# Optimization experiments

Hardware: AMD Instinct MI355X
Metric: run time of the kernel (lower is better)

Reference implementation:

```python
"""Hybrid diffusion / flow-matching backbone: DEPTH layers with parallel head groups.

Each layer applies an adaLN-modulated RMSNorm, then ONE combined input projection whose
columns are split among three token mixers running side by side on the same normalised input:
  A) differential attention (6 heads, 2-D axial rotary),
  B) chunked spatial-gating MLP (gMLP style, 4 channel groups, 128-position chunks, bidirectional),
  C) multi-head latent attention (6 heads, low-rank q / kv compression, decoupled 2-D rotary key).
Head-group outputs are concatenated and sent through ONE output projection, gated residual add,
then an adaLN-modulated RMSNorm + squared-ReLU MLP, gated residual add.
Context tokens are an un-noised prefix through the same weights, modulated by c_ctx; they read
only context, latent tokens read context + latent in one softmax. Final RMSNorm on the latent stream.

Inputs: x (BATCH, SEQ, D_MODEL), c (BATCH, D_MODEL), ctx (BATCH, CTX_LEN, D_MODEL), c_ctx (D_MODEL,),
plus per-layer parameters stacked on a leading DEPTH axis.
Output: (BATCH, SEQ, D_MODEL) latent stream.
"""
import math
import jax, jax.numpy as jnp
from jax import lax
import numpy as np

D_MODEL = 2048
BATCH = 4
SEQ = 2048
DEPTH = 2

CTX_LEN = 256
GRID_W = 64
Q_BLOCK = 128
EPS = 1e-6
ROPE_THETA = 10000.0

DA_HEADS = 6
DA_QK_DIM = 64
DA_V_DIM = 2 * DA_QK_DIM
DA_WIDTH = DA_HEADS * DA_V_DIM
DA_QK_COLS = DA_HEADS * 2 * DA_QK_DIM
DA_SCALE = DA_QK_DIM ** -0.5

GM_GROUPS = 4
GM_CH = 128
GM_CHUNK = 128
GM_WIDTH = GM_GROUPS * GM_CH

MLA_HEADS = 6
MLA_Q_RANK = 512
MLA_KV_RANK = 512
MLA_NOPE = 128
MLA_ROPE = 64
MLA_V = 128
MLA_WIDTH = MLA_HEADS * MLA_V
MLA_SCALE = (MLA_NOPE + MLA_ROPE) ** -0.5

ROT_DIM = 64
MIX_WIDTH = DA_WIDTH + GM_WIDTH + MLA_WIDTH
IN_SIZES = (DA_QK_COLS, DA_QK_COLS, DA_WIDTH, GM_WIDTH, GM_WIDTH, MLA_Q_RANK, MLA_KV_RANK, MLA_ROPE)
IN_COLS = sum(IN_SIZES)
D_FF = 4 * D_MODEL


def rms_norm(x, g):
    xf = x.astype(jnp.float32)
    y = xf * lax.rsqrt(jnp.mean(xf * xf, axis=-1, keepdims=True) + EPS)
    return (y * g.astype(jnp.float32)).astype(x.dtype)


def modulate(h, shift, scale):
    return h * (1.0 + scale) + shift


def axial_rope_tables(rows):
    row = jnp.repeat(jnp.arange(rows, dtype=jnp.float32), GRID_W)
    col = jnp.tile(jnp.arange(GRID_W, dtype=jnp.float32), rows)
    n_f = ROT_DIM // 4
    inv = ROPE_THETA ** (-jnp.arange(n_f, dtype=jnp.float32) / n_f)
    ang = jnp.concatenate([row[:, None] * inv, col[:, None] * inv], axis=-1)
    return jnp.cos(ang), jnp.sin(ang)


def apply_rope(x, cos, sin):
    extra = x.ndim - 3
    cs = cos.reshape(cos.shape[:1] + (1,) * extra + cos.shape[1:]).astype(x.dtype)
    sn = sin.reshape(sin.shape[:1] + (1,) * extra + sin.shape[1:]).astype(x.dtype)
    xp = x.reshape(x.shape[:-1] + (x.shape[-1] // 2, 2))
    x0, x1 = xp[..., 0], xp[..., 1]
    return jnp.stack([x0 * cs - x1 * sn, x0 * sn + x1 * cs], axis=-1).reshape(x.shape)


def split_in(z):
    offs = [int(o) for o in np.cumsum(IN_SIZES)[:-1]]
    return jnp.split(z, offs, axis=-1)


def over_query_blocks(fn, *qs):
    b, n = qs[0].shape[:2]
    nb = n // Q_BLOCK
    blocks = tuple(jnp.moveaxis(q.reshape((b, nb, Q_BLOCK) + q.shape[2:]), 1, 0) for q in qs)
    out = lax.map(lambda blk: fn(*blk), blocks)
    out = jnp.moveaxis(out, 0, 1)
    return out.reshape((b, n) + out.shape[3:])


def diff_attention(q, k, v, lam, scale):
    s = jnp.einsum('bqhcd,bkhcd->bhcqk', q, k).astype(jnp.float32) * scale
    p = jax.nn.softmax(s, axis=-1)
    w = p[:, :, 0] - lam * p[:, :, 1]
    return jnp.einsum('bhqk,bkhd->bqhd', w.astype(v.dtype), v)


def mla_attention(q_nope, q_rope, k_nope, k_rope, v, scale):
    s = (jnp.einsum('bqhd,bkhd->bhqk', q_nope, k_nope)
         + jnp.einsum('bqhr,bkr->bhqk', q_rope, k_rope)).astype(jnp.float32) * scale
    p = jax.nn.softmax(s, axis=-1).astype(v.dtype)
    return jnp.einsum('bhqk,bkhd->bqhd', p, v)


def chunk_spatial_gating(u, v, w_spatial, b_spatial):
    b, n = u.shape[:2]
    vb = v.reshape(b, n // GM_CHUNK, GM_CHUNK, GM_GROUPS, GM_CH)
    mixed = jnp.einsum('gpq,bmqgc->bmpgc', w_spatial, vb) + b_spatial.T[None, None, :, :, None]
    return (u * mixed.reshape(b, n, GM_GROUPS, GM_CH)).reshape(b, n, GM_WIDTH)


def keys_values(z, g_mla_kv, w_mla_ukv, rope):
    b, n, _ = z.shape
    _, k, v, _, _, _, ckv, kr = split_in(z)
    k = k.reshape(b, n, DA_HEADS, 2, DA_QK_DIM)
    v = v.reshape(b, n, DA_HEADS, DA_V_DIM)
    kv = (rms_norm(ckv, g_mla_kv) @ w_mla_ukv).reshape(b, n, MLA_HEADS, MLA_NOPE + MLA_V)
    k_nope, v_mla = kv[..., :MLA_NOPE], kv[..., MLA_NOPE:]
    if rope is not None:
        cos, sin = rope
        k = apply_rope(k, cos, sin)
        kr = apply_rope(kr, cos, sin)
    return k, v, k_nope, kr, v_mla


def queries_and_gating(z, g_gm_v, w_spatial, b_spatial, g_mla_q, w_mla_uq, rope):
    b, n, _ = z.shape
    q, _, _, gu, gv, cq, _, _ = split_in(z)
    q = q.reshape(b, n, DA_HEADS, 2, DA_QK_DIM)
    qm = (rms_norm(cq, g_mla_q) @ w_mla_uq).reshape(b, n, MLA_HEADS, MLA_NOPE + MLA_ROPE)
    q_nope, q_rope = qm[..., :MLA_NOPE], qm[..., MLA_NOPE:]
    if rope is not None:
        cos, sin = rope
        q = apply_rope(q, cos, sin)
        q_rope = apply_rope(q_rope, cos, sin)
    u = jax.nn.gelu(gu, approximate=False).reshape(b, n, GM_GROUPS, GM_CH)
    v = rms_norm(jax.nn.gelu(gv, approximate=False).reshape(b, n, GM_GROUPS, GM_CH), g_gm_v)
    gated = chunk_spatial_gating(u, v, w_spatial, b_spatial)
    return q, q_nope, q_rope, gated


def diff_head_out(o, g_da_sub, lam_init):
    b, n = o.shape[:2]
    return (rms_norm(o, g_da_sub) * (1.0 - lam_init)).reshape(b, n, DA_WIDTH)


def sq_relu_mlp(h, w_fc1, w_fc2):
    return jnp.square(jax.nn.relu(h @ w_fc1)) @ w_fc2


def setup_inputs(seed: int = 0) -> dict:
    key = jax.random.key(seed)
    ks = jax.random.split(key, 25)
    f32 = jnp.float32

    def nrm(k, shape, scale):
        return jax.random.normal(k, shape, f32) * scale

    def gain(k, shape):
        return 1.0 + 0.02 * jax.random.normal(k, shape, f32)

    return {
        'x': nrm(ks[0], (BATCH, SEQ, D_MODEL), 1.0),
        'c': nrm(ks[1], (BATCH, D_MODEL), 1.0),
        'ctx': nrm(ks[2], (BATCH, CTX_LEN, D_MODEL), 1.0),
        'c_ctx': nrm(ks[3], (D_MODEL,), 1.0),
        'w_mod': nrm(ks[4], (DEPTH, D_MODEL, 6 * D_MODEL), 0.5 * D_MODEL ** -0.5),
        'b_mod': nrm(ks[5], (DEPTH, 6 * D_MODEL), 0.01),
        'g_norm_mix': gain(ks[6], (DEPTH, D_MODEL)),
        'g_norm_mlp': gain(ks[7], (DEPTH, D_MODEL)),
        'w_in': nrm(ks[8], (DEPTH, D_MODEL, IN_COLS), D_MODEL ** -0.5),
        'lam_q1': nrm(ks[9], (DEPTH, DA_QK_DIM), 0.1),
        'lam_k1': nrm(ks[10], (DEPTH, DA_QK_DIM), 0.1),
        'lam_q2': nrm(ks[11], (DEPTH, DA_QK_DIM), 0.1),
        'lam_k2': nrm(ks[12], (DEPTH, DA_QK_DIM), 0.1),
        'g_da_sub': gain(ks[13], (DEPTH, DA_V_DIM)),
        'g_gm_v': gain(ks[14], (DEPTH, GM_GROUPS, GM_CH)),
        'w_spatial': nrm(ks[15], (DEPTH, GM_GROUPS, GM_CHUNK, GM_CHUNK), GM_CHUNK ** -0.5),
        'b_spatial': gain(ks[16], (DEPTH, GM_GROUPS, GM_CHUNK)),
        'g_mla_q': gain(ks[17], (DEPTH, MLA_Q_RANK)),
        'w_mla_uq': nrm(ks[18], (DEPTH, MLA_Q_RANK, MLA_HEADS * (MLA_NOPE + MLA_ROPE)), MLA_Q_RANK ** -0.5),
        'g_mla_kv': gain(ks[19], (DEPTH, MLA_KV_RANK)),
        'w_mla_ukv': nrm(ks[20], (DEPTH, MLA_KV_RANK, MLA_HEADS * (MLA_NOPE + MLA_V)), MLA_KV_RANK ** -0.5),
        'w_out': nrm(ks[21], (DEPTH, MIX_WIDTH, D_MODEL), MIX_WIDTH ** -0.5),
        'w_fc1': nrm(ks[22], (DEPTH, D_MODEL, D_FF), D_MODEL ** -0.5),
        'w_fc2': nrm(ks[23], (DEPTH, D_FF, D_MODEL), D_FF ** -0.5),
        'g_final': gain(ks[24], (D_MODEL,)),
    }


def reference(x, c, ctx, c_ctx, w_mod, b_mod, g_norm_mix, g_norm_mlp, w_in,
              lam_q1, lam_k1, lam_q2, lam_k2, g_da_sub, g_gm_v, w_spatial, b_spatial,
              g_mla_q, w_mla_uq, g_mla_kv, w_mla_ukv, w_out, w_fc1, w_fc2, g_final):
    n = x.shape[1]
    rows = n // GRID_W
    rope = axial_rope_tables(rows)
    xc = ctx
    sc_lat = jax.nn.silu(c)
    sc_ctx = jax.nn.silu(c_ctx)

    for l in range(DEPTH):
        update_ctx = l < DEPTH - 1
        lam_init = 0.8 - 0.6 * math.exp(-0.3 * l)
        f32 = jnp.float32
        lam = (jnp.exp(jnp.sum(lam_q1[l].astype(f32) * lam_k1[l].astype(f32)))
               - jnp.exp(jnp.sum(lam_q2[l].astype(f32) * lam_k2[l].astype(f32))) + lam_init)

        mod = sc_lat @ w_mod[l] + b_mod[l]
        mod_c = sc_ctx @ w_mod[l] + b_mod[l]
        sh1, sc1, gt1, sh2, sc2, gt2 = jnp.split(mod[:, None, :], 6, axis=-1)
        csh1, csc1, cgt1, csh2, csc2, cgt2 = jnp.split(mod_c, 6, axis=-1)

        h = modulate(rms_norm(x, g_norm_mix[l]), sh1, sc1)
        hc = modulate(rms_norm(xc, g_norm_mix[l]), csh1, csc1)
        z = h @ w_in[l]
        zc = hc @ w_in[l]

        k, v, kn, kr, vm = keys_values(z, g_mla_kv[l], w_mla_ukv[l], rope)
        kc, vc, knc, krc, vmc = keys_values(zc, g_mla_kv[l], w_mla_ukv[l], None)
        q, qn, qr, gated = queries_and_gating(z, g_gm_v[l], w_spatial[l], b_spatial[l],
                                              g_mla_q[l], w_mla_uq[l], rope)

        k_all = jnp.concatenate([kc, k], axis=1)
        v_all = jnp.concatenate([vc, v], axis=1)
        kn_all = jnp.concatenate([knc, kn], axis=1)
        kr_all = jnp.concatenate([krc, kr], axis=1)
        vm_all = jnp.concatenate([vmc, vm], axis=1)
        o_da = over_query_blocks(lambda qb: diff_attention(qb, k_all, v_all, lam, DA_SCALE), q)
        o_mla = over_query_blocks(
            lambda qnb, qrb: mla_attention(qnb, qrb, kn_all, kr_all, vm_all, MLA_SCALE), qn, qr)
        heads = jnp.concatenate([diff_head_out(o_da, g_da_sub[l], lam_init), gated,
                                 o_mla.reshape(o_mla.shape[0], n, MLA_WIDTH)], axis=-1)
        x = x + gt1 * (heads @ w_out[l])

        h2 = modulate(rms_norm(x, g_norm_mlp[l]), sh2, sc2)
        x = x + gt2 * sq_relu_mlp(h2, w_fc1[l], w_fc2[l])

        if update_ctx:
            qc, qnc, qrc, gated_c = queries_and_gating(zc, g_gm_v[l], w_spatial[l], b_spatial[l],
                                                       g_mla_q[l], w_mla_uq[l], None)
            o_da_c = diff_attention(qc, kc, vc, lam, DA_SCALE)
            o_mla_c = mla_attention(qnc, qrc, knc, krc, vmc, MLA_SCALE)
            heads_c = jnp.concatenate([diff_head_out(o_da_c, g_da_sub[l], lam_init), gated_c,
                                       o_mla_c.reshape(o_mla_c.shape[0], CTX_LEN, MLA_WIDTH)], axis=-1)
            xc = xc + cgt1 * (heads_c @ w_out[l])
            h2c = modulate(rms_norm(xc, g_norm_mlp[l]), csh2, csc2)
            xc = xc + cgt2 * sq_relu_mlp(h2c, w_fc1[l], w_fc2[l])

    return rms_norm(x, g_final)
```

## Files before the change

### kernel.hip

```cpp
#include <hip/hip_runtime.h>
#include <hip/hip_cooperative_groups.h>
#include <cstdio>
#include <cstdint>
namespace cg = cooperative_groups;
namespace pg8 {
#define PG8_LAS __attribute__((address_space(3)))
typedef unsigned short bf16_t;
typedef short bf16x8 __attribute__((ext_vector_type(8)));
typedef float f32x4 __attribute__((ext_vector_type(4)));
typedef unsigned u32x4 __attribute__((ext_vector_type(4)));
constexpr int BM = 256, BK = 64, HALF = 128, HTB = HALF * BK * 2  , STAGE_BYTES = 8 * HTB, NXCD = 8, WGM = 8;

__host__ __device__ __forceinline__ int lds_byte(int r, int c) { const int st = (r >> 4) * 2 + (c >> 5), rr = r & 15, cc = c & 31, ob = rr * 64 + cc * 2; return st * 1024 + (ob ^ (((ob >> 9) & 1) << 5)); }
__host__ __device__ __forceinline__ void stage_rc(int b, int& R, int& C) { const int st = b / 1024, sb = b % 1024, swz = sb ^ (((sb >> 9) & 1) << 5); R = (st >> 1) * 16 + swz / 64; C = (st & 1) * 32 + (swz % 64) / 2; }
__host__ __device__ __forceinline__ int perm32(int rho) { const int n = rho >> 4, i = rho & 15; return 8 * (i >> 2) + 4 * n + (i & 3); }

struct Unit { int pm, pn, k0, ks; };
struct Gemm { const bf16_t* A; const bf16_t* Bt; int M, N, K, ld; };

__device__ __forceinline__ unsigned cvt_pk_bf16(float lo, float hi) { unsigned r; asm volatile("v_cvt_pk_bf16_f32 %0, %1, %2" : "=v"(r) : "v"(lo), "v"(hi)); return r; }
typedef float f32x2 __attribute__((ext_vector_type(2)));
__device__ __forceinline__ f32x2 gelu_pk(f32x2 v) {
    const f32x2 av = __builtin_elementwise_abs(v), d = av * 0.2316418882f + 1.0f;
    f32x2 t; t.x = __builtin_amdgcn_rcpf(d.x); t.y = __builtin_amdgcn_rcpf(d.y);
// ... 125 lines not shown

#define GAS __attribute__((address_space(1)))
#define LAS __attribute__((address_space(3)))
typedef unsigned short bf16;
typedef float f32x4 __attribute__((ext_vector_type(4)));
typedef float f32x2 __attribute__((ext_vector_type(2)));
typedef float f32x16 __attribute__((ext_vector_type(16)));
typedef short bf16x8 __attribute__((ext_vector_type(8)));
typedef short s16x4 __attribute__((ext_vector_type(4)));
typedef unsigned u32x4 __attribute__((ext_vector_type(4)));
typedef unsigned u32x2 __attribute__((ext_vector_type(2)));

constexpr int NB = 4, SEQ = 2048, CTX = 256, DM = 2048, DEPTH = 2, FF = 8192;
constexpr int TOK = CTX + SEQ;
constexpr int M = NB * TOK;
constexpr int NZ = 4416, NZP = 4608;
constexpr int NUQ = 1152, NUQP = 1280, NUKV = 1536, RANK = 512;
constexpr int MODW = 6 * DM;
constexpr float EPS = 1e-6f;
constexpr float LOG2E = 1.4426950408889634f;
constexpr float DA_QS = 0.125f * LOG2E;
constexpr float MLA_QS = 0.07216878364870322f * LOG2E;
constexpr int NWAVES = 8, NTHR = 512;

enum { I_X = 0, I_C, I_CTX, I_CCTX, I_WMOD, I_BMOD, I_GMIX, I_GMLP, I_WIN, I_LQ1, I_LK1, I_LQ2, I_LK2, I_GDASUB, I_GGMV, I_WSP, I_BSP,
       I_GMQ, I_WUQ, I_GMKV, I_WUKV, I_WOUT, I_WFC1, I_WFC2, I_GFINAL, N_IN };

constexpr size_t al256(size_t x) { return (x + 255) / 256 * 256; }
constexpr size_t WS_ROPE  = 0;
constexpr size_t WS_SCAL  = WS_ROPE + 8192;
constexpr size_t WS_BAR   = WS_SCAL + 256;
constexpr size_t WS_MOD   = WS_BAR + 16384;
constexpr size_t WS_MODP  = al256(WS_MOD + (size_t)DEPTH * 5 * MODW * 4);
constexpr size_t WS_WIN   = al256(WS_MODP + (size_t)DEPTH * 32 * 5 * MODW * 4);
constexpr size_t WS_WOUT  = al256(WS_WIN + (size_t)DEPTH * NZP * DM * 2);
constexpr size_t WS_WFC1  = al256(WS_WOUT + (size_t)DEPTH * DM * DM * 2);
constexpr size_t WS_WFC2  = al256(WS_WFC1 + (size_t)DEPTH * FF * DM * 2);
constexpr size_t WS_WUQ   = al256(WS_WFC2 + (size_t)DEPTH * DM * FF * 2);
constexpr size_t WS_WUKV  = al256(WS_WUQ + (size_t)DEPTH * NUQP * RANK * 2);
constexpr size_t WS_WSP   = al256(WS_WUKV + (size_t)DEPTH * NUKV * RANK * 2);
constexpr size_t WS_XW    = al256(WS_WSP + (size_t)DEPTH * 4 * 128 * 128 * 2);
constexpr size_t WS_HN    = al256(WS_XW + (size_t)M * DM * 4);
constexpr size_t WS_QDA   = al256(WS_HN + (size_t)M * DM * 2);
constexpr size_t WS_KDA   = al256(WS_QDA + (size_t)M * 768 * 2);
constexpr size_t WS_VDA   = al256(WS_KDA + (size_t)M * 768 * 2);
constexpr size_t WS_U     = al256(WS_VDA + (size_t)M * 768 * 2);
constexpr size_t WS_GV    = al256(WS_U + (size_t)M * 512 * 4);
constexpr size_t WS_GVSS  = al256(WS_GV + (size_t)M * 512 * 4);
constexpr size_t WS_CQSS  = al256(WS_GVSS + (size_t)M * 16 * 4);
constexpr size_t WS_CKVSS = al256(WS_CQSS + (size_t)M * 8 * 4);
constexpr size_t WS_CQ    = al256(WS_CKVSS + (size_t)M * 8 * 4);
constexpr size_t WS_CKV   = al256(WS_CQ + (size_t)M * 512 * 2);
constexpr size_t WS_KMLA  = al256(WS_CKV + (size_t)M * 512 * 2);
constexpr size_t WS_VMLA  = al256(WS_KMLA + (size_t)M * 1152 * 2);
constexpr size_t WS_QMLA  = al256(WS_VMLA + (size_t)M * 768 * 2);
constexpr size_t WS_HEADS = al256(WS_QMLA + (size_t)M * 1152 * 2);
constexpr size_t WS_ACT   = al256(WS_HEADS + (size_t)M * DM * 2);
constexpr size_t WS_STASH = al256(WS_ACT + (size_t)M * FF * 2);
constexpr size_t WS_SLAB  = al256(WS_STASH + (size_t)256 * 64 * 512 * 4);
constexpr size_t WS_END   = al256(WS_SLAB + (size_t)8 * 1024 * DM * 4);

constexpr int LDS_BYTES = 131072 + 1024;

__device__ __forceinline__ unsigned cvtpk(float lo, float hi) { unsigned r; asm volatile("v_cvt_pk_bf16_f32 %0, %1, %2" : "=v"(r) : "v"(lo), "v"(hi)); return r; }
__device__ __forceinline__ u32x4 pack8(f32x4 a, f32x4 b) { u32x4 w; w.x = cvtpk(a[0], a[1]); w.y = cvtpk(a[2], a[3]); w.z = cvtpk(b[0], b[1]); w.w = cvtpk(b[2], b[3]); return w; }
__device__ __forceinline__ float wave_sum(float v) {
#pragma unroll
// ... 5 lines not shown
struct Args { const float* in[N_IN]; float* out; unsigned char* ws; int ph_lo, ph_hi; };
struct Frame {
    LAS unsigned char* lds;
    int G, vcu;
    float* out; unsigned char* ws;
};
#define WSP(T, off) ((T*)(F.ws + (off)))
template <int I> __device__ __forceinline__ const float* inp() {
    unsigned long long p; asm volatile("s_load_dwordx2 %0, %1, %2\n\ts_waitcnt lgkmcnt(0)" : "=s"(p) : "s"(__builtin_amdgcn_kernarg_segment_ptr()), "n"(I * 8) : "memory"); return (const float*)p; }

__device__ __forceinline__ const float* xrow_in(const Args& A, const Frame& F, int row) {
    const int b = row / TOK, rr = row - b * TOK;
    return rr < CTX ? inp<I_CTX>() + (size_t)(b * CTX + rr) * DM : inp<I_X>() + (size_t)(b * SEQ + rr - CTX) * DM;
}

__device__ __forceinline__ void p0_transpose_item(const float* W, int K, int N, bf16* WT, const float* kscale, LAS float* scr, int item, int lane) {
    const int nblk = N / 32, kb = item / nblk, nb = item % nblk, k0 = 64 * kb, n0 = 32 * nb;
    { const int r8 = lane >> 3, c4 = (lane & 7) * 4; f32x4 v[8];
#pragma unroll
      for (int i = 0; i < 8; ++i) v[i] = *(const f32x4*)(W + (size_t)(k0 + r8 + 8 * i) * N + n0 + c4);
#pragma unroll
      for (int i = 0; i < 8; ++i) { const int kk = r8 + 8 * i; const float s = kscale ? kscale[k0 + kk] : 1.f; LAS float* d = scr + kk * 33 + c4;
          d[0] = v[i][0] * s; d[1] = v[i][1] * s; d[2] = v[i][2] * s; d[3] = v[i][3] * s; } }
    asm volatile("s_waitcnt lgkmcnt(0)" ::: "memory");
    const int c = lane & 7;
#pragma unroll
    for (int j = 0; j < 4; ++j) { const int n = (lane >> 3) + 8 * j; const LAS float* s = scr + (8 * c) * 33 + n;
        u32x4 o; o.x = cvtpk(s[0 * 33], s[1 * 33]); o.y = cvtpk(s[2 * 33], s[3 * 33]); o.z = cvtpk(s[4 * 33], s[5 * 33]); o.w = cvtpk(s[6 * 33], s[7 * 33]);
        *(u32x4*)(WT + (size_t)(n0 + n) * K + k0 + 8 * c) = o; }
    asm volatile("s_waitcnt lgkmcnt(0)" ::: "memory");
}
__device__ __forceinline__ float silu_f(float x) { return x / (1.f + __expf(-x)); }

__device__ __forceinline__ void p0_mod_item(const Args& A, const Frame& F, LAS float* scr, int item, int lane) {
    const int l = item / (32 * 48), r = item % (32 * 48), kc = r / 48, nc = r % 48;
    const int k = kc * 64 + lane;
#pragma unroll
    for (int bb = 0; bb < 5; ++bb) { const float cv = bb < 4 ? inp<I_C>()[bb * DM + k] : inp<I_CCTX>()[k]; scr[bb * 64 + lane] = silu_f(cv); }
    asm volatile("s_waitcnt lgkmcnt(0)" ::: "memory");
    const float* W = inp<I_WMOD>() + ((size_t)l * DM + kc * 64) * MODW + nc * 256 + lane * 4;
    f32x4 acc[5];
#pragma unroll
    for (int bb = 0; bb < 5; ++bb) acc[bb] = (f32x4){0.f, 0.f, 0.f, 0.f};
#pragma unroll 8
    for (int kk = 0; kk < 64; ++kk) { const f32x4 w = *(const f32x4*)(W + (size_t)kk * MODW);
#pragma unroll
        for (int bb = 0; bb < 5; ++bb) acc[bb] += w * scr[bb * 64 + kk]; }
    float* P = WSP(float, WS_MODP) + ((size_t)(l * 32 + kc) * 5) * MODW + nc * 256 + lane * 4;
#pragma unroll
    for (int bb = 0; bb < 5; ++bb) *(f32x4*)(P + (size_t)bb * MODW) = acc[bb];
    asm volatile("s_waitcnt lgkmcnt(0)" ::: "memory");
}

enum { J_IN = 1, J_OUT = 2, J_FC1 = 4, J_FC2 = 8, J_UQ = 16, J_UKV = 32 };
__device__ __forceinline__ void conv_weights(const Args& A, const Frame& F, int l, int jobs, int wcu, int ncu, int shift = 0) {
    int tid_ = threadIdx.x; asm volatile("" : "+v"(tid_)); const int ptid = tid_, plane = ptid & 63, pwave = __builtin_amdgcn_readfirstlane(ptid >> 6);
    LAS float* scr = (LAS float*)(F.lds + pwave * 16384);
    const int NGW = ncu * NWAVES, gw = (wcu * NWAVES + pwave + NGW - (shift % NGW)) % NGW;
    constexpr int T_IN = (DM / 64) * (NZ / 32), T_OUT = (DM / 64) * (DM / 32), T_FC1 = (DM / 64) * (FF / 32), T_FC2 = (FF / 64) * (DM / 32), T_UQ = (RANK / 64) * (NUQ / 32), T_UKV = (RANK / 64) * (NUKV / 32);
    const int n_in = (jobs & J_IN) ? T_IN : 0, n_out = (jobs & J_OUT) ? T_OUT : 0, n_fc1 = (jobs & J_FC1) ? T_FC1 : 0, n_fc2 = (jobs & J_FC2) ? T_FC2 : 0, n_uq = (jobs & J_UQ) ? T_UQ : 0, n_ukv = (jobs & J_UKV) ? T_UKV : 0;
    const int total = n_in + n_out + n_fc1 + n_fc2 + n_uq + n_ukv;
    for (int it = gw; it < total; it += NGW) {
        int r = it;
        if (r < n_in)  { p0_transpose_item(inp<I_WIN>() + (size_t)l * DM * NZ, DM, NZ, WSP(bf16, WS_WIN) + (size_t)l * NZP * DM, nullptr, scr, r, plane); continue; } r -= n_in;
        if (r < n_out) { p0_transpose_item(inp<I_WOUT>() + (size_t)l * DM * DM, DM, DM, WSP(bf16, WS_WOUT) + (size_t)l * DM * DM, nullptr, scr, r, plane); continue; } r -= n_out;
        if (r < n_fc1) { p0_transpose_item(inp<I_WFC1>() + (size_t)l * DM * FF, DM, FF, WSP(bf16, WS_WFC1) + (size_t)l * FF * DM, nullptr, scr, r, plane); continue; } r -= n_fc1;
        if (r < n_fc2) { p0_transpose_item(inp<I_WFC2>() + (size_t)l * FF * DM, FF, DM, WSP(bf16, WS_WFC2) + (size_t)l * DM * FF, nullptr, scr, r, plane); continue; } r -= n_fc2;
        if (r < n_uq)  { p0_transpose_item(inp<I_WUQ>() + (size_t)l * RANK * NUQ, RANK, NUQ, WSP(bf16, WS_WUQ) + (size_t)l * NUQP * RANK, inp<I_GMQ>() + l * RANK, scr, r, plane); continue; } r -= n_uq;
        p0_transpose_item(inp<I_WUKV>() + (size_t)l * RANK * NUKV, RANK, NUKV, WSP(bf16, WS_WUKV) + (size_t)l * NUKV * RANK, inp<I_GMKV>() + l * RANK, scr, r, plane);
    }
}
#ifndef DEFER_CONV
#define DEFER_CONV 1
#endif
__device__ __forceinline__ void p0_prologue(const Args& A, const Frame& F) {
    int tid_ = threadIdx.x; asm volatile("" : "+v"(tid_)); const int ptid = tid_, plane = ptid & 63, pwave = __builtin_amdgcn_readfirstlane(ptid >> 6);
    LAS float* scr = (LAS float*)(F.lds + pwave * 16384);
    const int gw = F.vcu * NWAVES + pwave, NGW = F.G * NWAVES;
    constexpr int I_MOD = DEPTH * 32 * 48;
    for (int it = gw; it < I_MOD; it += NGW) p0_mod_item(A, F, scr, it, plane);
    if (DEFER_CONV) conv_weights(A, F, 0, J_IN | J_UQ | J_UKV, F.vcu, F.G, I_MOD);
    else for (int l = 0; l < DEPTH; ++l) conv_weights(A, F, l, J_IN | J_OUT | J_FC1 | J_FC2 | J_UQ | J_UKV, F.vcu, F.G, I_MOD);
    const int gt = F.vcu * NTHR + ptid, NGT = F.G * NTHR;
    for (int i = gt; i < DEPTH * (NZP - NZ) * DM / 8; i += NGT) { const int l = i / ((NZP - NZ) * DM / 8), r = i % ((NZP - NZ) * DM / 8);
        *(u32x4*)(WSP(bf16, WS_WIN) + ((size_t)l * NZP + NZ) * DM + (size_t)r * 8) = (u32x4){0u, 0u, 0u, 0u}; }
    for (int i = gt; i < DEPTH * (NUQP - NUQ) * RANK / 8; i += NGT) { const int l = i / ((NUQP - NUQ) * RANK / 8), r = i % ((NUQP - NUQ) * RANK / 8);
        *(u32x4*)(WSP(bf16, WS_WUQ) + ((size_t)l * NUQP + NUQ) * RANK + (size_t)r * 8) = (u32x4){0u, 0u, 0u, 0u}; }
    for (int i = gt; i < DEPTH * 4 * 128 * 128 / 8; i += NGT) { const f32x4 a = *(const f32x4*)(inp<I_WSP>() + (size_t)i * 8), b = *(const f32x4*)(inp<I_WSP>() + (size_t)i * 8 + 4);
        *(u32x4*)(WSP(bf16, WS_WSP) + (size_t)i * 8) = pack8(a, b); }
    if (gt < 64 * 16) { const int pos = gt >> 4, f = gt & 15; const float inv = powf(10000.0f, -(float)f / 16.0f); const float ang = (float)pos * inv;
        WSP(float, WS_ROPE)[gt] = cosf(ang); WSP(float, WS_ROPE)[1024 + gt] = sinf(ang); }
    if (gt < 64 * DEPTH) {
        const int l = gt >> 6; const float a = inp<I_LQ1>()[l * 64 + plane] * inp<I_LK1>()[l * 64 + plane], b = inp<I_LQ2>()[l * 64 + plane] * inp<I_LK2>()[l * 64 + plane];
        const float sa = wave_sum(a), sb = wave_sum(b); const float lam_init = 0.8f - 0.6f * expf(-0.3f * (float)l);
        if (plane == 0) WSP(float, WS_SCAL)[l] = expf(sa) - expf(sb) + lam_init;
    }
}
__device__ __forceinline__ void p0b_modreduce(const Args& A, const Frame& F) {
    int tid_ = threadIdx.x; asm volatile("" : "+v"(tid_)); const int ptid = tid_, plane = ptid & 63, pwave = __builtin_amdgcn_readfirstlane(ptid >> 6);
    const int gt = F.vcu * NTHR + ptid, NGT = F.G * NTHR;
    for (int i = gt; i < DEPTH * 5 * MODW; i += NGT) { const int l = i / (5 * MODW), r = i % (5 * MODW), n = r % MODW;
        float s = inp<I_BMOD>()[l * MODW + n]; const float* P = WSP(float, WS_MODP) + (size_t)l * 32 * 5 * MODW + r;
#pragma unroll 8
        for (int kc = 0; kc < 32; ++kc) s += P[(size_t)kc * 5 * MODW];
        WSP(float, WS_MOD)[i] = s; }
}

__device__ __forceinline__ void norm_phase(const Args& A, const Frame& F, int l, int src_mode, const float* g, int shoff, const float* slab, bool skip_ctx) {
    int tid_ = threadIdx.x; asm volatile("" : "+v"(tid_)); const int ptid = tid_, plane = ptid & 63, pwave = __builtin_amdgcn_readfirstlane(ptid >> 6);
    const int gw = F.vcu * NWAVES + pwave, NGW = F.G * NWAVES;
    for (int row = gw; row < M; row += NGW) {
        const int b = row / TOK, rr = row - b * TOK; const bool isctx = rr < CTX; const int bsel = isctx ? 4 : b;
        if (isctx && skip_ctx) continue;
        const bool from_in = src_mode == 1 || (src_mode == 2 && isctx);
        const float* xr = from_in ? xrow_in(A, F, row) : WSP(float, WS_XW) + (size_t)row * DM;
        const float* md = WSP(float, WS_MOD) + ((size_t)l * 5 + bsel) * MODW + shoff;
        f32x4 v[8]; float s = 0.f;
#pragma unroll
        for (int j = 0; j < 8; ++j) v[j] = *(const f32x4*)(xr + 4 * plane + 256 * j);
        if (isctx && slab) {
            const float* sp = slab + (size_t)(b * CTX + rr) * DM + 4 * plane;
            for (int ks = 0; ks < 8; ++ks) {
#pragma unroll
                for (int j = 0; j < 8; ++j) v[j] += *(const f32x4*)(sp + (size_t)ks * 1024 * DM + 256 * j); }
            float* xo = WSP(float, WS_XW) + (size_t)row * DM + 4 * plane;
#pragma unroll
            for (int j = 0; j < 8; ++j) *(f32x4*)(xo + 256 * j) = v[j];
        }
#pragma unroll
        for (int j = 0; j < 8; ++j) s += (v[j].x * v[j].x + v[j].y * v[j].y) + (v[j].z * v[j].z + v[j].w * v[j].w);
        const float rstd = 1.0f / sqrtf(wave_sum(s) * (1.f / DM) + EPS);
        bf16* o = WSP(bf16, WS_HN) + (size_t)row * DM;
#pragma unroll
        for (int j = 0; j < 8; ++j) { const int c = 4 * plane + 256 * j; const f32x4 gg = *(const f32x4*)(g + c), sh = *(const f32x4*)(md + c), sc = *(const f32x4*)(md + DM + c);
            const f32x4 y = (v[j] * rstd) * gg * (sc + 1.0f) + sh; u32x2 w; w.x = cvtpk(y.x, y.y); w.y = cvtpk(y.z, y.w); *(u32x2*)(o + c) = w; }
    }
}
__device__ __forceinline__ void final_norm_phase(const Args& A, const Frame& F) {
    int tid_ = threadIdx.x; asm volatile("" : "+v"(tid_)); const int ptid = tid_, plane = ptid & 63, pwave = __builtin_amdgcn_readfirstlane(ptid >> 6);
    const int gw = F.vcu * NWAVES + pwave, NGW = F.G * NWAVES; const float* g = inp<I_GFINAL>();
// ... 101 lines not shown
                const int c = wc * 32 + 8 * fq;
                *(u32x4*)((bf16*)(ws + WS_KMLA) + (size_t)row * 1152 + u.pn * 192 + c) = pack8(acc[ai][0][m][0] * rs, acc[ai][0][m][1] * rs);
                *(u32x4*)((bf16*)(ws + WS_VMLA) + (size_t)row * 768 + u.pn * 128 + c) = pack8(acc[ai][1][m][0] * rs, acc[ai][1][m][1] * rs);
            }
    }
};
struct EpiQ {
    static constexpr bool PERM = true, AFTER_DRAIN = false;
    unsigned char* ws; const float* ropetab;
    __device__ __forceinline__ void operator()(const f32x4 (&acc)[2][2][4][2], const pg8::Unit& u, int wr, int wc, int fr_, int fq_) const {
        int fr = fr_, fq = fq_; asm volatile("" : "+v"(fr), "+v"(fq));
#pragma unroll
        for (int ai = 0; ai < 2; ++ai)
#pragma unroll
            for (int m = 0; m < 4; ++m) {
                const int row = u.pm * 256 + ai * 128 + wr * 64 + m * 16 + fr;
                const int b = row / TOK, rr = row - b * TOK; const bool lat = rr >= CTX; const int t = rr - CTX, prow = (t >> 6) & 31, pcol = t & 63;
                const float rs = rstd8((const float*)(ws + WS_CQSS) + (size_t)row * 8, 1.f / RANK) * MLA_QS;
#pragma unroll
                for (int bj = 0; bj < 2; ++bj) {
                    const int col = u.pn * 256 + bj * 128 + wc * 32 + 8 * fq;
                    if (col < NUQ) {
                        f32x4 v0 = acc[ai][bj][m][0] * rs, v1 = acc[ai][bj][m][1] * rs;
                        const int hd = col / 192, i = col - hd * 192;
                        if (lat && i >= 128) { const int j0 = (i - 128) >> 1; rope8(v0, v1, ropetab, j0 < 16 ? prow : pcol, j0 & 15); }
                        *(u32x4*)((bf16*)(ws + WS_QMLA) + (size_t)row * 1152 + col) = pack8(v0, v1);
                    }
                }
            }
    }
};
struct EpiResid {
    static constexpr bool PERM = true, AFTER_DRAIN = false;
    unsigned char* ws; const float* xin; const float* cin; const float* gate; bool from_inputs;
    __device__ __forceinline__ void operator()(const f32x4 (&acc)[2][2][4][2], const pg8::Unit& u, int wr, int wc, int fr_, int fq_) const {
        int fr = fr_, fq = fq_; asm volatile("" : "+v"(fr), "+v"(fq));
        const int b = u.pm / 9; const bool isctx = (u.pm - b * 9) == 0; const int bsel = isctx ? 4 : b;
        const int c0 = u.pn * 256 + wc * 32 + 8 * fq;
        const float* gp = gate + (size_t)bsel * MODW + c0;
        const int row0 = u.pm * 256 + wr * 64 + fr, rr0 = row0 - b * TOK;
        const float* bp = (from_inputs ? (isctx ? cin + (size_t)(b * CTX + rr0) * DM : xin + (size_t)(b * SEQ + rr0 - CTX) * DM) : (const float*)(ws + WS_XW) + (size_t)row0 * DM) + c0;
        float* op = (float*)(ws + WS_XW) + (size_t)row0 * DM + c0;
        f32x4 g[2][2];
#pragma unroll
        for (int bj = 0; bj < 2; ++bj) { g[bj][0] = *(const f32x4*)(gp + bj * 128); g[bj][1] = *(const f32x4*)(gp + bj * 128 + 4); }
#pragma unroll
        for (int ai = 0; ai < 2; ++ai)
#pragma unroll
            for (int m = 0; m < 4; ++m) {
#pragma unroll
                for (int bj = 0; bj < 2; ++bj) {
                    const f32x4 b0 = *(const f32x4*)(bp + bj * 128), b1 = *(const f32x4*)(bp + bj * 128 + 4);
                    *(f32x4*)(op + bj * 128) = b0 + g[bj][0] * acc[ai][bj][m][0]; *(f32x4*)(op + bj * 128 + 4) = b1 + g[bj][1] * acc[ai][bj][m][1]; }
                const int adv = (m == 3 ? 80 : 16) * DM; bp += adv; op += adv; asm volatile("" : "+v"(bp), "+v"(op));
            }
    }
};
struct EpiSlab {
    static constexpr bool PERM = true, AFTER_DRAIN = false;
    float* slab; const float* gate;
    __device__ __forceinline__ void operator()(const f32x4 (&acc)[2][2][4][2], const pg8::Unit& u, int wr, int wc, int fr_, int fq_) const {
        int fr = fr_, fq = fq_; asm volatile("" : "+v"(fr), "+v"(fq));
        const int b = u.pm / 9; const int c0 = u.pn * 256 + wc * 32 + 8 * fq; const float* gp = gate + c0;
        float* op = slab + ((size_t)u.ks * 1024 + b * CTX + wr * 64 + fr) * DM + c0;
        f32x4 g[2][2];
#pragma unroll
        for (int bj = 0; bj < 2; ++bj) { g[bj][0] = *(const f32x4*)(gp + bj * 128); g[bj][1] = *(const f32x4*)(gp + bj * 128 + 4); }
#pragma unroll
        for (int ai = 0; ai < 2; ++ai)
#pragma unroll
            for (int m = 0; m < 4; ++m) {
#pragma unroll
                for (int bj = 0; bj < 2; ++bj) { *(f32x4*)(op + bj * 128) = g[bj][0] * acc[ai][bj][m][0]; *(f32x4*)(op + bj * 128 + 4) = g[bj][1] * acc[ai][bj][m][1]; }
                op += (m == 3 ? 80 : 16) * DM; asm volatile("" : "+v"(op));
            }
// ... 327 lines not shown
    { const int sc = (tid & 15) * 8; const float* up = WSP(float, WS_U) + (size_t)(r0 + (tid >> 4)) * 512 + g * 128 + sc; bf16* hp = WSP(bf16, WS_HEADS) + (size_t)(r0 + (tid >> 4)) * DM + 768 + g * 128 + sc;
#pragma unroll
      for (int i = 0; i < 4; ++i) { const LAS float* mp = mix + ((tid >> 4) + 32 * i) * 128 + sc; const f32x4 m0 = *(const LAS f32x4*)mp, m1 = *(const LAS f32x4*)(mp + 4);
          const f32x4 u0 = *(const f32x4*)up, u1 = *(const f32x4*)(up + 4); *(u32x4*)hp = pack8(u0 * m0, u1 * m1);
          up += 32 * 512; hp += 32 * (size_t)DM; asm volatile("" : "+v"(up), "+v"(hp)); } }
    __syncthreads();
}
#undef SBAR
}

#ifndef MK_SPLIT
#define MK_SPLIT 0
#endif
constexpr int PH_PER_LAYER = 8, PH_FINAL = 2 + PH_PER_LAYER * DEPTH, N_PHASES = PH_FINAL + 1;

__global__ void __launch_bounds__(NTHR, 2) fwd_kernel(Args args) {
    extern __shared__ __attribute__((aligned(16))) unsigned char lds_raw[];
    cg::grid_group grid = cg::this_grid();
    Frame F;
    F.lds = (LAS unsigned char*)lds_raw;
    F.G = gridDim.x; { const int bx = blockIdx.x; F.vcu = (F.G % 8 == 0) ? (bx % 8) * (F.G / 8) + bx / 8 : bx; }
    const Args& A = args;
    F.out = args.out; F.ws = args.ws;
    const int lo = args.ph_lo, hi = args.ph_hi;
#ifndef PH_MASK
#define PH_MASK 0x7ff
#endif
#define PHM(j) (((PH_MASK) >> (j)) & 1)
#ifndef RPT_MASK
#define RPT_MASK 0
#endif
#define NREP(j) ((((RPT_MASK) >> (j)) & 1) ? 2 : 1)
#define IN(k) (lo <= (k) && (k) < hi)
#define SEAM(k) do { if (IN(k) && IN((k) + 1)) xcd_barrier(xb); } while (0)
    const float* ropetab = WSP(float, WS_ROPE);
    volatile LAS unsigned* MISC = (volatile LAS unsigned*)(F.lds + 131072);
    if (threadIdx.x < 64) MISC[threadIdx.x] = 0u;
    unsigned* barw = (unsigned*)(F.ws + WS_BAR);
    if (blockIdx.x == 0) for (int i = threadIdx.x; i < XCD_BAR_WORDS; i += NTHR) barw[i] = 0u;
    __syncthreads();
    XcdBarrier xb; xb.bar = barw; xb.x = 0; xb.st = MISC + 8;

    for (int rep_ = 0; rep_ < NREP(0); ++rep_) { if (rep_) xcd_barrier(xb); if (PHM(0) && IN(0)) { p0_prologue(A, F); } }
    if (IN(0) && IN(1)) { grid.sync(); }
    xb = xcd_barrier_post(barw, MISC + 8);
    for (int rep_ = 0; rep_ < NREP(1); ++rep_) { if (rep_) xcd_barrier(xb); if (PHM(1) && IN(1)) { p0b_modreduce(A, F); } } SEAM(1);

    for (int l = 0; l < DEPTH; ++l) {
        const int pb = 2 + PH_PER_LAYER * l; const bool last = (l == DEPTH - 1); const bool first = (l == 0);
        const float* modl = WSP(float, WS_MOD) + (size_t)l * 5 * MODW;
        for (int rep_ = 0; rep_ < NREP(2); ++rep_) { if (rep_) xcd_barrier(xb); if (PHM(2) && IN(pb + 0)) { norm_phase(A, F, l, first ? 1 : 0, inp<I_GMIX>() + l * DM, 0, first ? nullptr : WSP(float, WS_SLAB), false); } } SEAM(pb + 0);
        for (int rep_ = 0; rep_ < NREP(3); ++rep_) { if (rep_) xcd_barrier(xb); if (PHM(3) && IN(pb + 1)) {
            pg8::Gemm g{WSP(bf16, WS_HN), WSP(bf16, WS_WIN) + (size_t)l * NZP * DM, M, NZP, DM, DM}; TileOrder S; S.init(NZP, F.G, (int)blockIdx.x, 0);
            EpiZ E{F.ws, ropetab};
            pg8::gemm_phase<EpiZ, TileOrder, true, true>(F.lds, g, S, E);
        } } SEAM(pb + 1);
        for (int rep_ = 0; rep_ < NREP(4); ++rep_) { if (rep_) xcd_barrier(xb); if (PHM(4) && IN(pb + 2)) {
            const bool split = F.G == 256; const int xg = F.vcu >> 5, xl = F.vcu & 31; const bool isaux = !split || xl >= 24;
            const int naux = split ? 64 : F.G, caux = split ? xg * 8 + (xl - 24) : F.vcu, catt = xg * 24 + xl;
            if (!isaux) { att::da_latent(A, F, l, catt); }
            else {
                { pg8::Gemm g{WSP(bf16, WS_CKV), WSP(bf16, WS_WUKV) + (size_t)l * NUKV * RANK, M, NUKV, RANK, RANK}; TileOrder S; S.init(NUKV, naux, split ? (xl - 24) * 8 + xg : caux, 0);
                  EpiKV E{F.ws}; pg8::gemm_phase<EpiKV, TileOrder, true, true>(F.lds, g, S, E); }
                { pg8::Gemm g{WSP(bf16, WS_CQ), WSP(bf16, WS_WUQ) + (size_t)l * NUQP * RANK, M, NUQP, RANK, RANK}; TileOrder S; S.init(NUQP, naux, split ? (xl - 24) * 8 + xg : caux, last ? 1 : 0);
                  EpiQ E{F.ws, ropetab}; pg8::gemm_phase<EpiQ, TileOrder, true, true>(F.lds, g, S, E); }
                for (int un = caux; un < 72 * 4; un += naux) { const int ch = un >> 2, g = un & 3; if (last && (ch % 18) < 2) continue; att::gate_unit(A, F, l, ch, g); }
                if (!last) for (int un = caux; un < 24; un += naux) att::da_ctx(A, F, l, un);
                if (!split) for (int un = caux; un < 192; un += naux) att::da_latent(A, F, l, un);
                if (DEFER_CONV) { __syncthreads(); conv_weights(A, F, l, J_OUT, caux, naux); __syncthreads(); }
            }
        } } SEAM(pb + 2);
        for (int rep_ = 0; rep_ < NREP(5); ++rep_) { if (rep_) xcd_barrier(xb); if (PHM(5) && IN(pb + 3)) {
            const bool split = F.G == 256; const int xg = F.vcu >> 5, xl = F.vcu & 31; const bool isaux = !split || xl >= 24;
            const int naux = split ? 64 : F.G, caux = split ? xg * 8 + (xl - 24) : F.vcu, catt = xg * 24 + xl;
            if (split) { if (!isaux) att::mla_latent(A, F, catt); else if (!last && caux < 24) att::mla_ctx(A, F, caux); }
            else att::mla_phase(A, F, !last);
            if (DEFER_CONV && isaux) { __syncthreads(); conv_weights(A, F, l, last ? (J_FC1 | J_FC2) : J_FC1, caux, naux); __syncthreads(); }
        } } SEAM(pb + 3);
        for (int rep_ = 0; rep_ < NREP(6); ++rep_) { if (rep_) xcd_barrier(xb); if (PHM(6) && IN(pb + 4)) {
            { pg8::Gemm g{WSP(bf16, WS_HEADS), WSP(bf16, WS_WOUT) + (size_t)l * DM * DM, M, DM, DM, DM}; TileOrder S; S.init(DM, F.G, (int)blockIdx.x, 1);
              EpiResid E{F.ws, inp<I_X>(), inp<I_CTX>(), modl + 2 * DM, first};
              pg8::gemm_phase<EpiResid, TileOrder, true, true>(F.lds, g, S, E); }
            if (!last) {
              pg8::Gemm g{WSP(bf16, WS_HEADS), WSP(bf16, WS_WOUT) + (size_t)l * DM * DM, M, DM, DM / 8, DM}; TileOrder S; S.init(DM, F.G, (int)blockIdx.x, 3, 8, DM / 8);
              EpiSlab E{WSP(float, WS_SLAB), modl + 4 * MODW + 2 * DM};
              pg8::gemm_phase<EpiSlab, TileOrder, true, true>(F.lds, g, S, E); }
        } } SEAM(pb + 4);
        for (int rep_ = 0; rep_ < NREP(7); ++rep_) { if (rep_) xcd_barrier(xb); if (PHM(7) && IN(pb + 5)) { norm_phase(A, F, l, first ? 2 : 0, inp<I_GMLP>() + l * DM, 3 * DM, last ? nullptr : WSP(float, WS_SLAB), last); } } SEAM(pb + 5);
        for (int rep_ = 0; rep_ < NREP(8); ++rep_) { if (rep_) xcd_barrier(xb); if (PHM(8) && IN(pb + 6)) {
            pg8::Gemm g{WSP(bf16, WS_HN), WSP(bf16, WS_WFC1) + (size_t)l * FF * DM, M, FF, DM, DM}; TileOrder S; S.init(FF, F.G, (int)blockIdx.x, last ? 1 : 0);
            EpiFc1 E{F.ws};
            pg8::gemm_phase<EpiFc1, TileOrder, true, true>(F.lds, g, S, E);
            if (DEFER_CONV && !last) {
                const int nun = 36 * (FF / 256), rem = nun % F.G, nidle = rem ? F.G - rem : F.G, cid = rem ? (int)blockIdx.x - rem : (int)blockIdx.x;
                if (cid >= 0) { __syncthreads(); conv_weights(A, F, l, J_FC2, cid, nidle); conv_weights(A, F, l + 1, J_IN | J_UQ | J_UKV, cid, nidle); __syncthreads(); }
            }
        } } SEAM(pb + 6);
        for (int rep_ = 0; rep_ < NREP(9); ++rep_) { if (rep_) xcd_barrier(xb); if (PHM(9) && IN(pb + 7)) {
            { pg8::Gemm g{WSP(bf16, WS_ACT), WSP(bf16, WS_WFC2) + (size_t)l * DM * FF, M, DM, FF, FF}; TileOrder S; S.init(DM, F.G, (int)blockIdx.x, 1);
              EpiResid E{F.ws, inp<I_X>(), inp<I_CTX>(), modl + 5 * DM, false};
              pg8::gemm_phase<EpiResid, TileOrder, true, true>(F.lds, g, S, E); }
            if (!last) {
              pg8::Gemm g{WSP(bf16, WS_ACT), WSP(bf16, WS_WFC2) + (size_t)l * DM * FF, M, DM, FF / 8, FF}; TileOrder S; S.init(DM, F.G, (int)blockIdx.x, 3, 8, FF / 8);
              EpiSlab E{WSP(float, WS_SLAB), modl + 4 * MODW + 5 * DM};
              pg8::gemm_phase<EpiSlab, TileOrder, true, true>(F.lds, g, S, E); }
        } } SEAM(pb + 7);
    }
    for (int rep_ = 0; rep_ < NREP(10); ++rep_) { if (rep_) xcd_barrier(xb); if (PHM(10) && IN(PH_FINAL)) { final_norm_phase(A, F); } }
#undef IN
#undef SEAM
}

extern "C" void kernel_launch(void* const* d_in, const int* in_sizes, int n_in, void* d_out, int out_size, void* d_ws, size_t ws_size, hipStream_t stream) {
    static int grid = 0;
    if (grid == 0) {
        if (n_in != N_IN || ws_size < WS_END || out_size != NB * SEQ * DM) { fprintf(stderr, "kernel_launch: unexpected shapes: n_in %d ws %zu (need %zu) out %d\n", n_in, ws_size, (size_t)WS_END, out_size); grid = -1; return; }
        int dev = 0, cus = 0, per_cu = 0;
        if (hipGetDevice(&dev) != hipSuccess || hipDeviceGetAttribute(&cus, hipDeviceAttributeMultiprocessorCount, dev) != hipSuccess) { fprintf(stderr, "kernel_launch: device query failed\n"); grid = -1; return; }
        if (hipFuncSetAttribute((const void*)fwd_kernel, hipFuncAttributeMaxDynamicSharedMemorySize, LDS_BYTES) != hipSuccess) { fprintf(stderr, "kernel_launch: hipFuncSetAttribute failed\n"); grid = -1; return; }
        if (hipOccupancyMaxActiveBlocksPerMultiprocessor(&per_cu, (const void*)fwd_kernel, NTHR, LDS_BYTES) != hipSuccess || per_cu < 1) { fprintf(stderr, "kernel_launch: occupancy query says %d blocks/CU\n", per_cu); (void)hipGetLastError(); per_cu = 1; }
        grid = cus * per_cu; if (grid > 256) grid = 256;
        grid -= grid % 8;
        fprintf(stderr, "kernel_launch: cus %d per_cu %d grid %d\n", cus, per_cu, grid);
    }
    if (grid <= 0) return;
    Args a{};
    for (int i = 0; i < N_IN; ++i) a.in[i] = (const float*)d_in[i];
    a.out = (float*)d_out; a.ws = (unsigned char*)d_ws;
#if MK_SPLIT
    for (int p = 0; p < N_PHASES; ++p) {
        a.ph_lo = p; a.ph_hi = p + 1; void* kargs[] = {&a};
        hipError_t e = hipLaunchCooperativeKernel((const void*)fwd_kernel, dim3(grid), dim3(NTHR), kargs, LDS_BYTES, stream);
        if (e != hipSuccess) { fprintf(stderr, "kernel_launch: launch of phase %d failed: %s\n", p, hipGetErrorString(e)); break; }
    }
#else
    a.ph_lo = 0; a.ph_hi = N_PHASES; void* kargs[] = {&a};
    hipError_t e = hipLaunchCooperativeKernel((const void*)fwd_kernel, dim3(grid), dim3(NTHR), kargs, LDS_BYTES, stream);
    if (e != hipSuccess) fprintf(stderr, "kernel_launch: cooperative launch failed: %s (grid %d)\n", hipGetErrorString(e), grid);
#endif
}
```

Measured before the change: 2.379 ms.

## Replace adaLN partial-sum reduce phase with atomic accumulation and defer layer-1 modulation

The adaLN modulation GEMV now accumulates its K-chunk partials directly into the modulation buffer with relaxed float atomics, with the bias added by the first chunk. This removes the separate reduction phase, its grid-wide barrier and the large partial-sum workspace. The barrier words and the modulation buffer are zeroed by a host-side memset before launch instead of inside the kernel. When conversion is deferred, the next layer's modulation GEMV runs on CUs left idle after the input-projection GEMM tail. The changes add atomic traffic and make the summation order nondeterministic, and repeated-phase timing runs now write to a dry scratch buffer.

Result: no change. 2.374 ms (-0.2%).

```diff
diff --git a/kernel.hip b/kernel.hip
--- a/kernel.hip
+++ b/kernel.hip
@@ -181,7 +181,7 @@
 constexpr size_t WS_BAR   = WS_SCAL + 256;
 constexpr size_t WS_MOD   = WS_BAR + 16384;
 constexpr size_t WS_MODP  = al256(WS_MOD + (size_t)DEPTH * 5 * MODW * 4);
-constexpr size_t WS_WIN   = al256(WS_MODP + (size_t)DEPTH * 32 * 5 * MODW * 4);
+constexpr size_t WS_WIN   = al256(WS_MODP + 256);
 constexpr size_t WS_WOUT  = al256(WS_WIN + (size_t)DEPTH * NZP * DM * 2);
 constexpr size_t WS_WFC1  = al256(WS_WOUT + (size_t)DEPTH * DM * DM * 2);
 constexpr size_t WS_WFC2  = al256(WS_WFC1 + (size_t)DEPTH * FF * DM * 2);
@@ -253,8 +253,8 @@
 }
 __device__ __forceinline__ float silu_f(float x) { return x / (1.f + __expf(-x)); }
 
-__device__ __forceinline__ void p0_mod_item(const Args& A, const Frame& F, LAS float* scr, int item, int lane) {
-    const int l = item / (32 * 48), r = item % (32 * 48), kc = r / 48, nc = r % 48;
+__device__ __forceinline__ void p0_mod_item(const Args& A, const Frame& F, LAS float* scr, int l, int item, int lane) {
+    const int kc = item / 48, nc = item % 48;
     const int k = kc * 64 + lane;
 #pragma unroll
     for (int bb = 0; bb < 5; ++bb) { const float cv = bb < 4 ? inp<I_C>()[bb * DM + k] : inp<I_CCTX>()[k]; scr[bb * 64 + lane] = silu_f(cv); }
@@ -267,10 +267,23 @@
     for (int kk = 0; kk < 64; ++kk) { const f32x4 w = *(const f32x4*)(W + (size_t)kk * MODW);
 #pragma unroll
         for (int bb = 0; bb < 5; ++bb) acc[bb] += w * scr[bb * 64 + kk]; }
-    float* P = WSP(float, WS_MODP) + ((size_t)(l * 32 + kc) * 5) * MODW + nc * 256 + lane * 4;
-#pragma unroll
-    for (int bb = 0; bb < 5; ++bb) *(f32x4*)(P + (size_t)bb * MODW) = acc[bb];
-    asm volatile("s_waitcnt lgkmcnt(0)" ::: "memory");
+    if (kc == 0) { const f32x4 bv = *(const f32x4*)(inp<I_BMOD>() + l * MODW + nc * 256 + lane * 4);
+#pragma unroll
+        for (int bb = 0; bb < 5; ++bb) acc[bb] += bv; }
+    LAS float* t = scr + 512;
+    float* Mo = WSP(float, WS_MOD) + (size_t)l * 5 * MODW + nc * 256 + lane;
+#pragma unroll
+    for (int bb = 0; bb < 5; ++bb) {
+        *(LAS f32x4*)(t + lane * 4) = acc[bb]; asm volatile("s_waitcnt lgkmcnt(0)" ::: "memory");
+#pragma unroll
+        for (int e = 0; e < 4; ++e) { const float v = t[e * 64 + lane]; __hip_atomic_fetch_add(Mo + (size_t)bb * MODW + e * 64, v, __ATOMIC_RELAXED, __HIP_MEMORY_SCOPE_AGENT); }
+        asm volatile("s_waitcnt lgkmcnt(0)" ::: "memory");
+    }
+}
+__device__ __forceinline__ void mod_gemv(const Args& A, const Frame& F, int l, int wcu, int ncu) {
+    int tid_ = threadIdx.x; asm volatile("" : "+v"(tid_)); const int ptid = tid_, plane = ptid & 63, pwave = __builtin_amdgcn_readfirstlane(ptid >> 6);
+    LAS float* scr = (LAS float*)(F.lds + pwave * 16384);
+    for (int it = wcu * NWAVES + pwave; it < 32 * 48; it += ncu * NWAVES) p0_mod_item(A, F, scr, l, it, plane);
 }
 
 enum { J_IN = 1, J_OUT = 2, J_FC1 = 4, J_FC2 = 8, J_UQ = 16, J_UKV = 32 };
@@ -298,8 +311,9 @@
     int tid_ = threadIdx.x; asm volatile("" : "+v"(tid_)); const int ptid = tid_, plane = ptid & 63, pwave = __builtin_amdgcn_readfirstlane(ptid >> 6);
     LAS float* scr = (LAS float*)(F.lds + pwave * 16384);
     const int gw = F.vcu * NWAVES + pwave, NGW = F.G * NWAVES;
-    constexpr int I_MOD = DEPTH * 32 * 48;
-    for (int it = gw; it < I_MOD; it += NGW) p0_mod_item(A, F, scr, it, plane);
+    constexpr int I_MOD = 32 * 48;
+    mod_gemv(A, F, 0, F.vcu, F.G);
+    if (!DEFER_CONV) for (int l = 1; l < DEPTH; ++l) mod_gemv(A, F, l, F.vcu, F.G);
     if (DEFER_CONV) conv_weights(A, F, 0, J_IN | J_UQ | J_UKV, F.vcu, F.G, I_MOD);
     else for (int l = 0; l < DEPTH; ++l) conv_weights(A, F, l, J_IN | J_OUT | J_FC1 | J_FC2 | J_UQ | J_UKV, F.vcu, F.G, I_MOD);
     const int gt = F.vcu * NTHR + ptid, NGT = F.G * NTHR;
@@ -317,16 +331,6 @@
         if (plane == 0) WSP(float, WS_SCAL)[l] = expf(sa) - expf(sb) + lam_init;
     }
 }
-__device__ __forceinline__ void p0b_modreduce(const Args& A, const Frame& F) {
-    int tid_ = threadIdx.x; asm volatile("" : "+v"(tid_)); const int ptid = tid_, plane = ptid & 63, pwave = __builtin_amdgcn_readfirstlane(ptid >> 6);
-    const int gt = F.vcu * NTHR + ptid, NGT = F.G * NTHR;
-    for (int i = gt; i < DEPTH * 5 * MODW; i += NGT) { const int l = i / (5 * MODW), r = i % (5 * MODW), n = r % MODW;
-        float s = inp<I_BMOD>()[l * MODW + n]; const float* P = WSP(float, WS_MODP) + (size_t)l * 32 * 5 * MODW + r;
-#pragma unroll 8
-        for (int kc = 0; kc < 32; ++kc) s += P[(size_t)kc * 5 * MODW];
-        WSP(float, WS_MOD)[i] = s; }
-}
-
 __device__ __forceinline__ void norm_phase(const Args& A, const Frame& F, int l, int src_mode, const float* g, int shoff, const float* slab, bool skip_ctx) {
     int tid_ = threadIdx.x; asm volatile("" : "+v"(tid_)); const int ptid = tid_, plane = ptid & 63, pwave = __builtin_amdgcn_readfirstlane(ptid >> 6);
     const int gw = F.vcu * NWAVES + pwave, NGW = F.G * NWAVES;
@@ -494,7 +498,7 @@
 };
 struct EpiResid {
     static constexpr bool PERM = true, AFTER_DRAIN = false;
-    unsigned char* ws; const float* xin; const float* cin; const float* gate; bool from_inputs;
+    unsigned char* ws; const float* xin; const float* cin; const float* gate; bool from_inputs; bool dry = false;
     __device__ __forceinline__ void operator()(const f32x4 (&acc)[2][2][4][2], const pg8::Unit& u, int wr, int wc, int fr_, int fq_) const {
         int fr = fr_, fq = fq_; asm volatile("" : "+v"(fr), "+v"(fq));
         const int b = u.pm / 9; const bool isctx = (u.pm - b * 9) == 0; const int bsel = isctx ? 4 : b;
@@ -502,7 +506,7 @@
         const float* gp = gate + (size_t)bsel * MODW + c0;
         const int row0 = u.pm * 256 + wr * 64 + fr, rr0 = row0 - b * TOK;
         const float* bp = (from_inputs ? (isctx ? cin + (size_t)(b * CTX + rr0) * DM : xin + (size_t)(b * SEQ + rr0 - CTX) * DM) : (const float*)(ws + WS_XW) + (size_t)row0 * DM) + c0;
-        float* op = (float*)(ws + WS_XW) + (size_t)row0 * DM + c0;
+        float* op = (float*)(ws + (dry ? WS_QDA : WS_XW)) + (size_t)row0 * DM + c0;
         f32x4 g[2][2];
 #pragma unroll
         for (int bj = 0; bj < 2; ++bj) { g[bj][0] = *(const f32x4*)(gp + bj * 128); g[bj][1] = *(const f32x4*)(gp + bj * 128 + 4); }
@@ -896,19 +900,16 @@
 #endif
 #define NREP(j) ((((RPT_MASK) >> (j)) & 1) ? 2 : 1)
 #define IN(k) (lo <= (k) && (k) < hi)
-#define SEAM(k) do { if (IN(k) && IN((k) + 1)) xcd_barrier(xb); } while (0)
+#define SEAM(k) do { if (IN(k) && IN((k) + ((k) == 0 ? 2 : 1))) xcd_barrier(xb); } while (0)
     const float* ropetab = WSP(float, WS_ROPE);
     volatile LAS unsigned* MISC = (volatile LAS unsigned*)(F.lds + 131072);
     if (threadIdx.x < 64) MISC[threadIdx.x] = 0u;
     unsigned* barw = (unsigned*)(F.ws + WS_BAR);
-    if (blockIdx.x == 0) for (int i = threadIdx.x; i < XCD_BAR_WORDS; i += NTHR) barw[i] = 0u;
     __syncthreads();
-    XcdBarrier xb; xb.bar = barw; xb.x = 0; xb.st = MISC + 8;
-
-    for (int rep_ = 0; rep_ < NREP(0); ++rep_) { if (rep_) xcd_barrier(xb); if (PHM(0) && IN(0)) { p0_prologue(A, F); } }
-    if (IN(0) && IN(1)) { grid.sync(); }
-    xb = xcd_barrier_post(barw, MISC + 8);
-    for (int rep_ = 0; rep_ < NREP(1); ++rep_) { if (rep_) xcd_barrier(xb); if (PHM(1) && IN(1)) { p0b_modreduce(A, F); } } SEAM(1);
+    if (args.ph_lo < 0) grid.sync();
+    XcdBarrier xb = xcd_barrier_post(barw, MISC + 8);
+
+    for (int rep_ = 0; rep_ < NREP(0); ++rep_) { if (rep_) xcd_barrier(xb); if (PHM(0) && IN(0)) { p0_prologue(A, F); } } SEAM(0);
 
     for (int l = 0; l < DEPTH; ++l) {
         const int pb = 2 + PH_PER_LAYER * l; const bool last = (l == DEPTH - 1); const bool first = (l == 0);
@@ -918,6 +919,10 @@
             pg8::Gemm g{WSP(bf16, WS_HN), WSP(bf16, WS_WIN) + (size_t)l * NZP * DM, M, NZP, DM, DM}; TileOrder S; S.init(NZP, F.G, (int)blockIdx.x, 0);
             EpiZ E{F.ws, ropetab};
             pg8::gemm_phase<EpiZ, TileOrder, true, true>(F.lds, g, S, E);
+            if (DEFER_CONV && !last) {
+                const int nun = 36 * (NZP / 256), rem = nun % F.G, nidle = rem ? F.G - rem : F.G, cid = rem ? (int)blockIdx.x - rem : (int)blockIdx.x;
+                if (cid >= 0) { __syncthreads(); mod_gemv(A, F, l + 1, cid, nidle); __syncthreads(); }
+            }
         } } SEAM(pb + 1);
         for (int rep_ = 0; rep_ < NREP(4); ++rep_) { if (rep_) xcd_barrier(xb); if (PHM(4) && IN(pb + 2)) {
             const bool split = F.G == 256; const int xg = F.vcu >> 5, xl = F.vcu & 31; const bool isaux = !split || xl >= 24;
@@ -943,7 +948,7 @@
         } } SEAM(pb + 3);
         for (int rep_ = 0; rep_ < NREP(6); ++rep_) { if (rep_) xcd_barrier(xb); if (PHM(6) && IN(pb + 4)) {
             { pg8::Gemm g{WSP(bf16, WS_HEADS), WSP(bf16, WS_WOUT) + (size_t)l * DM * DM, M, DM, DM, DM}; TileOrder S; S.init(DM, F.G, (int)blockIdx.x, 1);
-              EpiResid E{F.ws, inp<I_X>(), inp<I_CTX>(), modl + 2 * DM, first};
+              EpiResid E{F.ws, inp<I_X>(), inp<I_CTX>(), modl + 2 * DM, first, NREP(6) == 2 && rep_ == 0};
               pg8::gemm_phase<EpiResid, TileOrder, true, true>(F.lds, g, S, E); }
             if (!last) {
               pg8::Gemm g{WSP(bf16, WS_HEADS), WSP(bf16, WS_WOUT) + (size_t)l * DM * DM, M, DM, DM / 8, DM}; TileOrder S; S.init(DM, F.G, (int)blockIdx.x, 3, 8, DM / 8);
@@ -962,7 +967,7 @@
         } } SEAM(pb + 6);
         for (int rep_ = 0; rep_ < NREP(9); ++rep_) { if (rep_) xcd_barrier(xb); if (PHM(9) && IN(pb + 7)) {
             { pg8::Gemm g{WSP(bf16, WS_ACT), WSP(bf16, WS_WFC2) + (size_t)l * DM * FF, M, DM, FF, FF}; TileOrder S; S.init(DM, F.G, (int)blockIdx.x, 1);
-              EpiResid E{F.ws, inp<I_X>(), inp<I_CTX>(), modl + 5 * DM, false};
+              EpiResid E{F.ws, inp<I_X>(), inp<I_CTX>(), modl + 5 * DM, false, NREP(9) == 2 && rep_ == 0};
               pg8::gemm_phase<EpiResid, TileOrder, true, true>(F.lds, g, S, E); }
             if (!last) {
               pg8::Gemm g{WSP(bf16, WS_ACT), WSP(bf16, WS_WFC2) + (size_t)l * DM * FF, M, DM, FF / 8, FF}; TileOrder S; S.init(DM, F.G, (int)blockIdx.x, 3, 8, FF / 8);
@@ -988,6 +993,7 @@
         fprintf(stderr, "kernel_launch: cus %d per_cu %d grid %d\n", cus, per_cu, grid);
     }
     if (grid <= 0) return;
+    if (hipMemsetAsync((char*)d_ws + WS_BAR, 0, 16384 + (size_t)DEPTH * 5 * MODW * 4, stream) != hipSuccess) { fprintf(stderr, "kernel_launch: memset failed\n"); return; }
     Args a{};
     for (int i = 0; i < N_IN; ++i) a.in[i] = (const float*)d_in[i];
     a.out = (float*)d_out; a.ws = (unsigned char*)d_ws;
```
